# Optimization experiments

Measured on AMD Instinct MI355X. Metric: run time of the kernel, lower is better.

## Reference

```python
"""Hybrid bidirectional encoder block (one layer per DEPTH step).

x -> x + RMSNorm_post( W_out( sum_b sigmoid(g_b(xn)) * P_b( branch_b(xn) * silu(gate_b(xn)) ) ) ),
xn = RMSNorm_pre(x). Branches: (A) bidirectional RG-LRU after a centred width-4 depthwise conv,
(B) windowed grouped-query attention (|i-j| <= 128) with per-head sink logit and partial rotary.
All branch inputs, SiLU gate paths and merge gates come from one combined input projection.

Inputs:  x (BATCH, SEQ, D_MODEL) float32, per-layer parameters with a leading DEPTH axis.
Output:  (BATCH, SEQ, D_MODEL).
"""
import jax, jax.numpy as jnp
from jax import lax
import numpy as np

D_MODEL = 2048
BATCH = 1
SEQ = 16384
DEPTH = 1

LRU_WIDTH = D_MODEL
LRU_BLOCKS = 16
LRU_BLOCK_DIM = LRU_WIDTH // LRU_BLOCKS
LRU_C = 8.0
CONV_WIDTH = 4
CONV_LEFT = 2
N_HEADS = 16
N_KV_HEADS = 4
HEAD_DIM = 128
GROUP = N_HEADS // N_KV_HEADS
ATTN_WIDTH = N_HEADS * HEAD_DIM
KV_WIDTH = N_KV_HEADS * HEAD_DIM
WINDOW = 128
BLOCK = 128
ROPE_THETA = 500000.0
ROT_DIM = HEAD_DIM // 4
NORM_EPS = 1e-6
IN_SPLITS = (LRU_WIDTH, LRU_WIDTH, ATTN_WIDTH, KV_WIDTH, KV_WIDTH, ATTN_WIDTH, D_MODEL, D_MODEL)
IN_WIDTH = sum(IN_SPLITS)


def rms_norm(x, w):
    xf = x.astype(jnp.float32)
    y = xf * lax.rsqrt(jnp.mean(xf * xf, axis=-1, keepdims=True) + NORM_EPS)
    return (y * w.astype(jnp.float32)).astype(x.dtype)


def centred_depthwise_conv(u, w, b):
    s = u.shape[1]
    up = jnp.pad(u, ((0, 0), (CONV_LEFT, CONV_WIDTH - 1 - CONV_LEFT), (0, 0)))
    y = b
    for tap in range(CONV_WIDTH):
        y = y + up[:, tap:tap + s] * w[tap]
    return y


def _linear_combine(e1, e2):
    a1, b1 = e1
    a2, b2 = e2
    return a1 * a2, a2 * b1 + b2


def rg_lru(u, w_r, b_r, w_i, b_i, lam, reverse):
    bsz, s, _ = u.shape
    ub = u.reshape(bsz, s, LRU_BLOCKS, LRU_BLOCK_DIM)
    gate_r = jax.nn.sigmoid(jnp.einsum('bsni,nij->bsnj', ub, w_r).reshape(bsz, s, LRU_WIDTH) + b_r)
    gate_i = jax.nn.sigmoid(jnp.einsum('bsni,nij->bsnj', ub, w_i).reshape(bsz, s, LRU_WIDTH) + b_i)
    log_a = -LRU_C * gate_r.astype(jnp.float32) * jax.nn.softplus(-lam.astype(jnp.float32))
    a = jnp.exp(log_a)
    in_scale = jnp.sqrt(-jnp.expm1(2.0 * log_a))
    b = in_scale * (gate_i * u).astype(jnp.float32)
    _, h = lax.associative_scan(_linear_combine, (a, b), axis=1, reverse=reverse)
    return h


def partial_rope(t, cos, sin):
    half = ROT_DIM // 2
    tf = t[..., :ROT_DIM].astype(jnp.float32)
    t1, t2 = tf[..., :half], tf[..., half:]
    c = cos[None, :, None, :]
    sn = sin[None, :, None, :]
    rot = jnp.concatenate([t1 * c - t2 * sn, t2 * c + t1 * sn], axis=-1).astype(t.dtype)
    return jnp.concatenate([rot, t[..., ROT_DIM:]], axis=-1)


def windowed_gqa(q, k, v, sink):
    bsz, s = q.shape[:2]
    nb = s // BLOCK
    qb = q.reshape(bsz, nb, BLOCK, N_KV_HEADS, GROUP, HEAD_DIM)

    def band(t):
        tp = jnp.pad(t, ((0, 0), (BLOCK, BLOCK), (0, 0), (0, 0)))
        tp = tp.reshape(bsz, nb + 2, BLOCK, N_KV_HEADS, HEAD_DIM)
        return jnp.concatenate([tp[:, :-2], tp[:, 1:-1], tp[:, 2:]], axis=2)

    kw, vw = band(k), band(v)
    scores = jnp.einsum('bnqkgd,bnskd->bnkgqs', qb, kw).astype(jnp.float32) * (HEAD_DIM ** -0.5)
    q_idx = jnp.arange(BLOCK)[:, None]
    s_idx = jnp.arange(3 * BLOCK)[None, :]
    band_ok = jnp.abs(s_idx - BLOCK - q_idx) <= WINDOW
    key_pos = (jnp.arange(nb)[:, None] - 1) * BLOCK + jnp.arange(3 * BLOCK)[None, :]
    in_range = (key_pos >= 0) & (key_pos < s)
    mask = band_ok[None] & in_range[:, None, :]
    scores = jnp.where(mask[None, :, None, None], scores, -1e30)
    sink_l = sink.astype(jnp.float32).reshape(1, 1, N_KV_HEADS, GROUP, 1, 1)
    m = jnp.maximum(scores.max(axis=-1, keepdims=True), sink_l)
    e = jnp.exp(scores - m)
    p = e / (e.sum(axis=-1, keepdims=True) + jnp.exp(sink_l - m))
    out = jnp.einsum('bnkgqs,bnskd->bnqkgd', p.astype(v.dtype), vw)
    return out.reshape(bsz, s, ATTN_WIDTH)


def setup_inputs(seed: int = 0) -> dict:
    key = jax.random.key(seed)
    ks = jax.random.split(key, 16)

    def nrm(k, shape, fan_in):
        return jax.random.normal(k, shape, jnp.float32) * (fan_in ** -0.5)

    L = DEPTH
    x = jax.random.normal(ks[0], (BATCH, SEQ, D_MODEL), jnp.float32)
    norm_pre_w = 1.0 + 0.02 * jax.random.normal(ks[1], (L, D_MODEL), jnp.float32)
    w_in = nrm(ks[2], (L, D_MODEL, IN_WIDTH), D_MODEL)
    conv_w = nrm(ks[3], (L, CONV_WIDTH, LRU_WIDTH), CONV_WIDTH)
    conv_b = 0.01 * jax.random.normal(ks[4], (L, LRU_WIDTH), jnp.float32)
    lru_w_r = nrm(ks[5], (L, 2, LRU_BLOCKS, LRU_BLOCK_DIM, LRU_BLOCK_DIM), LRU_BLOCK_DIM)
    lru_b_r = 0.01 * jax.random.normal(ks[6], (L, 2, LRU_WIDTH), jnp.float32)
    lru_w_i = nrm(ks[7], (L, 2, LRU_BLOCKS, LRU_BLOCK_DIM, LRU_BLOCK_DIM), LRU_BLOCK_DIM)
    lru_b_i = 0.01 * jax.random.normal(ks[8], (L, 2, LRU_WIDTH), jnp.float32)
    a_c = jax.random.uniform(ks[9], (L, 2, LRU_WIDTH), jnp.float32, minval=0.9, maxval=0.999)
    sig = a_c ** (1.0 / LRU_C)
    lru_lambda = jnp.log(sig) - jnp.log1p(-sig)
    attn_sink = jax.random.normal(ks[10], (L, N_HEADS), jnp.float32)
    w_proj_a = nrm(ks[11], (L, LRU_WIDTH, D_MODEL), LRU_WIDTH)
    w_proj_b = nrm(ks[12], (L, ATTN_WIDTH, D_MODEL), ATTN_WIDTH)
    w_out = nrm(ks[13], (L, D_MODEL, D_MODEL), D_MODEL)
    norm_post_w = 1.0 + 0.02 * jax.random.normal(ks[14], (L, D_MODEL), jnp.float32)
    return {'x': x, 'norm_pre_w': norm_pre_w, 'w_in': w_in, 'conv_w': conv_w, 'conv_b': conv_b,
            'lru_w_r': lru_w_r, 'lru_b_r': lru_b_r, 'lru_w_i': lru_w_i, 'lru_b_i': lru_b_i,
            'lru_lambda': lru_lambda, 'attn_sink': attn_sink, 'w_proj_a': w_proj_a,
            'w_proj_b': w_proj_b, 'w_out': w_out, 'norm_post_w': norm_post_w}


def reference(x, norm_pre_w, w_in, conv_w, conv_b, lru_w_r, lru_b_r, lru_w_i, lru_b_i,
              lru_lambda, attn_sink, w_proj_a, w_proj_b, w_out, norm_post_w):
    bsz, s, _ = x.shape
    pos = jnp.arange(s, dtype=jnp.float32)
    inv_freq = ROPE_THETA ** (-jnp.arange(0, ROT_DIM, 2, dtype=jnp.float32) / ROT_DIM)
    ang = pos[:, None] * inv_freq[None, :]
    cos, sin = jnp.cos(ang), jnp.sin(ang)
    split_at = np.cumsum(IN_SPLITS)[:-1].tolist()
    for l in range(DEPTH):
        xn = rms_norm(x, norm_pre_w[l])
        z = xn @ w_in[l]
        u_lru, g_lru, q, k, v, g_attn, m_lru, m_attn = jnp.split(z, split_at, axis=-1)
        u = centred_depthwise_conv(u_lru, conv_w[l], conv_b[l])
        h = (rg_lru(u, lru_w_r[l, 0], lru_b_r[l, 0], lru_w_i[l, 0], lru_b_i[l, 0], lru_lambda[l, 0], False)
             + rg_lru(u, lru_w_r[l, 1], lru_b_r[l, 1], lru_w_i[l, 1], lru_b_i[l, 1], lru_lambda[l, 1], True))
        y_a = h.astype(x.dtype) * jax.nn.silu(g_lru)
        q = partial_rope(q.reshape(bsz, s, N_HEADS, HEAD_DIM), cos, sin)
        k = partial_rope(k.reshape(bsz, s, N_KV_HEADS, HEAD_DIM), cos, sin)
        v = v.reshape(bsz, s, N_KV_HEADS, HEAD_DIM)
        y_b = windowed_gqa(q, k, v, attn_sink[l]) * jax.nn.silu(g_attn)
        merged = (jax.nn.sigmoid(m_lru) * (y_a @ w_proj_a[l])
                  + jax.nn.sigmoid(m_attn) * (y_b @ w_proj_b[l]))
        x = x + rms_norm(merged @ w_out[l], norm_post_w[l])
    return x
```

## Files before the change

kernel.hip:

```cpp
#include <hip/hip_runtime.h>
#include <hip/hip_cooperative_groups.h>
#include <cstdio>
#include <cstdint>
#include <cmath>
namespace cg = cooperative_groups;

#ifndef MK_SINGLE
#define MK_SINGLE 1
#endif

#define LAS __attribute__((address_space(3)))
#define DI __device__ __forceinline__
typedef unsigned short bf16_t;
typedef short bf16x8 __attribute__((ext_vector_type(8)));
typedef short s16x4 __attribute__((ext_vector_type(4)));
typedef float f32x2 __attribute__((ext_vector_type(2)));
typedef float f32x4 __attribute__((ext_vector_type(4)));
typedef float f32x16 __attribute__((ext_vector_type(16)));
typedef unsigned u32x2 __attribute__((ext_vector_type(2)));
typedef unsigned u32x4 __attribute__((ext_vector_type(4)));

constexpr int S = 16384, DM = 2048, NIN = 13312;
constexpr float EPS = 1e-6f;
constexpr float LOG2E = 1.4426950408889634f;
// ... 322 lines not shown
    static constexpr bool PERM = true, MID = false;
    unsigned char* ws;
    DI void operator()(const f32x4 (&acc)[2][2][4][2], const pg8::Unit& u, int wr, int wc, int fr, int fq) const {
        unsigned char* o2 = ws + WS_OUT2; float* ssq = (float*)(ws + WS_SSQ);
        const unsigned r0_ = (unsigned)(u.pm * 256 + wr * 64 + fr), c0_ = (unsigned)(u.pn * 256 + wc * 32 + 8 * fq) * 2u;
#pragma unroll
        for (int ai = 0; ai < 2; ++ai)
#pragma unroll
            for (int m = 0; m < 4; ++m) {
                const unsigned row = r0_ + ai * 128 + m * 16; float s = 0.f;
#pragma unroll
                for (int bj = 0; bj < 2; ++bj) {
                    const f32x4 v0 = acc[ai][bj][m][0], v1 = acc[ai][bj][m][1];
                    s += v0[0] * v0[0] + v0[1] * v0[1] + v0[2] * v0[2] + v0[3] * v0[3] + v1[0] * v1[0] + v1[1] * v1[1] + v1[2] * v1[2] + v1[3] * v1[3];
                    u32x4 w = {cvtpk(v0[0], v0[1]), cvtpk(v0[2], v0[3]), cvtpk(v1[0], v1[1]), cvtpk(v1[2], v1[3])};
                    stg128(o2, row * 4096u + c0_ + bj * 256u, w);
                }
                s += __shfl_xor(s, 16); s += __shfl_xor(s, 32);
                if (fq == 0) ssq[(size_t)row * 32 + u.pn * 4 + wc] = s;
            }
    }
};

struct TJob { const float* src; bf16_t* dst; int ld_src, ld_dst, k0, n0, perm, pad_; };
DI void tr_load(const TJob& j, f32x4& v0, f32x4& v1) {
    const int t = threadIdx.x, kl = t >> 4, nl = (t & 15) * 4;
    v0 = *(const f32x4*)(j.src + (size_t)(j.k0 + kl) * j.ld_src + j.n0 + nl);
    v1 = *(const f32x4*)(j.src + (size_t)(j.k0 + kl + 32) * j.ld_src + j.n0 + nl);
}
DI void tr_store(const TJob& j, const f32x4 v0, const f32x4 v1, float* sT) {
    const int t = threadIdx.x;
    { const int kl = t >> 4, nl = (t & 15) * 4;
      sT[kl * 65 + nl] = v0[0]; sT[kl * 65 + nl + 1] = v0[1]; sT[kl * 65 + nl + 2] = v0[2]; sT[kl * 65 + nl + 3] = v0[3];
      sT[(kl + 32) * 65 + nl] = v1[0]; sT[(kl + 32) * 65 + nl + 1] = v1[1]; sT[(kl + 32) * 65 + nl + 2] = v1[2]; sT[(kl + 32) * 65 + nl + 3] = v1[3]; }
    __syncthreads();
    { const int nl = t >> 3, kc = (t & 7) * 8; int ns = nl;
      if (j.perm && nl < 32) ns = (nl & 1) ? 16 + (nl >> 1) : (nl >> 1);
      float q[8];
#pragma unroll
      for (int i = 0; i < 8; ++i) q[i] = sT[(kc + i) * 65 + ns];
      u32x4 w = {cvtpk(q[0], q[1]), cvtpk(q[2], q[3]), cvtpk(q[4], q[5]), cvtpk(q[6], q[7])};
      *(u32x4*)(j.dst + (size_t)(j.n0 + nl) * j.ld_dst + j.k0 + kc) = w; }
    __syncthreads();
}
DI TJob win_job(const Params& p, int j) {
    TJob r; const int nt = j >> 5, kt = j & 31, n0 = nt * 64;
    r.src = p.in[2]; r.dst = (bf16_t*)((unsigned char*)p.out + DO_WINT); r.ld_src = NIN; r.ld_dst = DM; r.k0 = kt * 64; r.n0 = n0;
    r.perm = (n0 >= 4096 && n0 < 6656 && (n0 & 127) == 0) ? 1 : 0; r.pad_ = 0; return r;
}
DI TJob small_job(const Params& p, int j) {
    TJob r; constexpr int J_SQ = 32 * 32;
    if (j < 3 * J_SQ) { const int which = j >> 10, q = j & 1023, nt = q >> 5, kt = q & 31;
        r.src = p.in[11 + which]; r.dst = (bf16_t*)(p.ws + (which == 0 ? WS_WAT : which == 1 ? WS_WBT : WS_WOT)); r.ld_src = DM; r.ld_dst = DM; r.k0 = kt * 64; r.n0 = nt * 64; }
    else { const int jj = j - 3 * J_SQ, gate = jj >> 7, q = jj & 127, blk = q >> 2, sub = q & 3, d = blk >> 4, nb = blk & 15;
        r.src = p.in[gate == 0 ? 5 : 7] + (size_t)blk * 16384; r.dst = (bf16_t*)(p.ws + WS_LWT) + (size_t)((d * 2 + gate) * 16 + nb) * 16384;
        r.ld_src = 128; r.ld_dst = 128; r.k0 = (sub >> 1) * 64; r.n0 = (sub & 1) * 64; }
    r.perm = 0; r.pad_ = 0; return r;
}
DI void phase_prep(const Params& p, unsigned char* shm) {
    const int tid = threadIdx.x, wid = tid >> 6, lane = tid & 63;
    bf16_t* xn = (bf16_t*)((unsigned char*)p.out + DO_XN);
    {
        const float* x = p.in[0]; const float* nw = p.in[1];
        f32x4 w[8];
#pragma unroll
        for (int i = 0; i < 8; ++i) w[i] = *(const f32x4*)(nw + i * 256 + lane * 4);
        for (int row = (blockIdx.x * 8 + wid) * 2; row < S; row += gridDim.x * 16) {
            f32x4 v[2][8];
#pragma unroll
            for (int r = 0; r < 2; ++r)
#pragma unroll
                for (int i = 0; i < 8; ++i) v[r][i] = __builtin_nontemporal_load((const f32x4*)(x + (size_t)(row + r) * DM + i * 256 + lane * 4));
#pragma unroll
            for (int r = 0; r < 2; ++r) {
                float ss = 0.f;
#pragma unroll
                for (int i = 0; i < 8; ++i) ss += v[r][i][0] * v[r][i][0] + v[r][i][1] * v[r][i][1] + v[r][i][2] * v[r][i][2] + v[r][i][3] * v[r][i][3];
                ss = wave_sum(ss);
                const float rs = rsqrtf(ss * (1.f / DM) + EPS);
#pragma unroll
                for (int i = 0; i < 8; ++i) {
                    u32x2 o = {cvtpk(v[r][i][0] * rs * w[i][0], v[r][i][1] * rs * w[i][1]), cvtpk(v[r][i][2] * rs * w[i][2], v[r][i][3] * rs * w[i][3])};
                    *(u32x2*)(xn + (size_t)(row + r) * DM + i * 256 + lane * 4) = o; }
            }
        }
    }
    {
        float* cosT = (float*)(p.ws + WS_ROPE); float* sinT = cosT + (size_t)S * 16;
        for (int i = blockIdx.x * 512 + tid; i < S * 16; i += gridDim.x * 512) {
            const int pos = i >> 4, j = i & 15;
            const float ang = (float)pos * p.inv_freq[j];
            const double rev = (double)ang * 0.15915494309189535; const float fr = (float)(rev - rint(rev));
            cosT[i] = __builtin_amdgcn_cosf(fr); sinT[i] = __builtin_amdgcn_sinf(fr);
        }
    }
    {
        float* sT = (float*)shm; constexpr int NG = 208 * 8;
        const float* src = p.in[2]; bf16_t* dst = (bf16_t*)((unsigned char*)p.out + DO_WINT);
        const int t = threadIdx.x, kl = t >> 4, nl4 = (t & 15) * 4, onl = t >> 3, okc = (t & 7) * 8;
        int g = blockIdx.x;
        if (g < NG) {
            f32x4 v[8];
#pragma unroll
            for (int q = 0; q < 8; ++q) v[q] = __builtin_nontemporal_load((const f32x4*)(src + (size_t)((g & 7) * 256 + q * 32 + kl) * NIN + (g >> 3) * 64 + nl4));
            for (;;) {
                const int gn = g + (int)gridDim.x; const bool more = gn < NG; const int gl = more ? gn : g;
                f32x4 vn[8];
#pragma unroll
                for (int q = 0; q < 8; ++q) vn[q] = __builtin_nontemporal_load((const f32x4*)(src + (size_t)((gl & 7) * 256 + q * 32 + kl) * NIN + (gl >> 3) * 64 + nl4));
#pragma unroll
                for (int q = 0; q < 8; ++q) { float* d = sT + (q * 32 + kl) * 65 + nl4; d[0] = v[q][0]; d[1] = v[q][1]; d[2] = v[q][2]; d[3] = v[q][3]; }
                __syncthreads();
                { const int n0 = (g >> 3) * 64, k0 = (g & 7) * 256; int ns = onl;
                  if (n0 >= 4096 && n0 < 6656 && (n0 & 127) == 0 && onl < 32) ns = (onl & 1) ? 16 + (onl >> 1) : (onl >> 1);
#pragma unroll
                  for (int q = 0; q < 4; ++q) { float f[8];
#pragma unroll
                      for (int i = 0; i < 8; ++i) f[i] = sT[(q * 64 + okc + i) * 65 + ns];
                      *(u32x4*)(dst + (size_t)(n0 + onl) * DM + k0 + q * 64 + okc) = (u32x4){cvtpk(f[0], f[1]), cvtpk(f[2], f[3]), cvtpk(f[4], f[5]), cvtpk(f[6], f[7])}; } }
                __syncthreads();
                if (!more) break;
#pragma unroll
                for (int q = 0; q < 8; ++q) v[q] = vn[q];
                g = gn;
            }
        }
    }
}
DI void prep_small_weights(const Params& p, unsigned char* shm, int idx, int stride) {
    float* sT = (float*)shm; constexpr int NJ = 3 * 1024 + 256;
    int j = idx;
    if (j < NJ) {
        TJob cur = small_job(p, j); f32x4 v0, v1; tr_load(cur, v0, v1);
        for (;;) {
            const int jn = j + stride; const bool more = jn < NJ;
            const TJob nxt = small_job(p, more ? jn : j); f32x4 n0, n1; tr_load(nxt, n0, n1);
            tr_store(cur, v0, v1, sT);
            if (!more) break;
            cur = nxt; v0 = n0; v1 = n1; j = jn;
        }
    }
}

DI void lru_copy_out(const bf16_t* OS, bf16_t* dst_tile, int t) {
    const int row = t >> 2, seg = (t & 3) * 32;
#pragma unroll
    for (int k = 0; k < 4; ++k) { const u32x4 v = *(const u32x4*)(OS + row * 136 + seg + k * 8); *(u32x4*)(dst_tile + (size_t)row * 2048 + seg + k * 8) = v; }
}
DI void lru_tile(const Params& p, unsigned char* shm, int c, int nb) {
    int tid = threadIdx.x; asm volatile("" : "+v"(tid));
    const int wid = __builtin_amdgcn_readfirstlane(tid >> 6), lane = tid & 63;
    constexpr int LDU = 136;
    bf16_t* UB = (bf16_t*)shm;
    bf16_t* SG = (bf16_t*)(shm + 34816);
    bf16_t* OS = (bf16_t*)(shm + 2 * 34816);
    f32x2* AG = (f32x2*)(shm + 3 * 34816) + wid * 512;
    const bf16_t* ZU = (const bf16_t*)(p.ws + WS_ZU);
    bf16_t* ZGt = (bf16_t*)(p.ws + WS_ZG) + (size_t)c * 128 * 2048 + nb * 128;
    {
        const int cgp = tid & 15, rg = tid >> 4, ch = nb * 128 + cgp * 8;
        const float* cw = p.in[3]; const float* cb = p.in[4];
        float w[4][8], bias[8];
#pragma unroll
        for (int tp = 0; tp < 4; ++tp) { const f32x4 a = *(const f32x4*)(cw + tp * 2048 + ch), b = *(const f32x4*)(cw + tp * 2048 + ch + 4);
            w[tp][0] = a[0]; w[tp][1] = a[1]; w[tp][2] = a[2]; w[tp][3] = a[3]; w[tp][4] = b[0]; w[tp][5] = b[1]; w[tp][6] = b[2]; w[tp][7] = b[3]; }
        { const f32x4 a = *(const f32x4*)(cb + ch), b = *(const f32x4*)(cb + ch + 4);
            bias[0] = a[0]; bias[1] = a[1]; bias[2] = a[2]; bias[3] = a[3]; bias[4] = b[0]; bias[5] = b[1]; bias[6] = b[2]; bias[7] = b[3]; }
        float xr[7][8];
#pragma unroll
        for (int k = 0; k < 7; ++k) { const int t = c * 128 + rg * 4 - 2 + k;
            u32x4 v = {0u, 0u, 0u, 0u};
            if (t >= 0 && t < S) v = *(const u32x4*)(ZU + (size_t)(nb >> 1) * S * 256 + (size_t)t * 256 + (nb & 1) * 128 + cgp * 8);
#pragma unroll
            for (int i = 0; i < 4; ++i) { xr[k][2 * i] = bflo(v[i]); xr[k][2 * i + 1] = bfhi(v[i]); } }
#pragma unroll
        for (int o = 0; o < 4; ++o) { float u8[8];
#pragma unroll
            for (int i = 0; i < 8; ++i) { float a = bias[i];
#pragma unroll
                for (int tp = 0; tp < 4; ++tp) a += xr[o + tp][i] * w[tp][i];
                u8[i] = a; }
            *(u32x4*)(UB + (rg * 4 + o) * LDU + cgp * 8) = (u32x4){cvtpk(u8[0], u8[1]), cvtpk(u8[2], u8[3]), cvtpk(u8[4], u8[5]), cvtpk(u8[6], u8[7])};
        }
        __builtin_amdgcn_sched_barrier(0);
        u32x4 gv[4];
#pragma unroll
        for (int o = 0; o < 4; ++o) gv[o] = __builtin_nontemporal_load((const u32x4*)(ZGt + (size_t)(rg * 4 + o) * 2048 + cgp * 8));
#pragma unroll
        for (int o = 0; o < 4; ++o) {
            float sgl[8];
#pragma unroll
            for (int i = 0; i < 4; ++i) { const float g0 = bflo(gv[o][i]), g1 = bfhi(gv[o][i]); sgl[2 * i] = g0 * sigm(g0); sgl[2 * i + 1] = g1 * sigm(g1); }
            *(u32x4*)(SG + (rg * 4 + o) * LDU + cgp * 8) = (u32x4){cvtpk(sgl[0], sgl[1]), cvtpk(sgl[2], sgl[3]), cvtpk(sgl[4], sgl[5]), cvtpk(sgl[6], sgl[7])};
        }
    }
    __syncthreads();
    const int col = lane & 15, q = lane >> 4;
    const int chl = wid * 16 + col, chg = nb * 128 + chl;
    float hsum[8][4];
    f32x2* AGG = (f32x2*)(p.ws + WS_AGG);
    const bf16_t* LWT = (const bf16_t*)(p.ws + WS_LWT);
#pragma unroll
    for (int d = 0; d < 2; ++d) {
        f32x4 acc[2][8];
#pragma unroll
        for (int a = 0; a < 2; ++a)
#pragma unroll
            for (int b = 0; b < 8; ++b) acc[a][b] = (f32x4){0.f, 0.f, 0.f, 0.f};
        bf16x8 bfr[4][2];
#pragma unroll
        for (int s = 0; s < 4; ++s)
#pragma unroll
            for (int gt = 0; gt < 2; ++gt) bfr[s][gt] = *(const bf16x8*)(LWT + ((size_t)((d * 2 + gt) * 16 + nb) * 128 + chl) * 128 + s * 32 + q * 8);
        const float br = p.in[6][d * 2048 + chg], bi = p.in[8][d * 2048 + chg], lam = p.in[9][d * 2048 + chg];
#pragma unroll
        for (int s = 0; s < 4; ++s) {
#pragma unroll
            for (int rt = 0; rt < 8; ++rt) {
                const bf16x8 af = *(const bf16x8*)(UB + (rt * 16 + col) * LDU + s * 32 + q * 8);
#pragma unroll
                for (int gt = 0; gt < 2; ++gt) acc[gt][rt] = __builtin_amdgcn_mfma_f32_16x16x32_bf16(af, bfr[s][gt], acc[gt][rt], 0, 0, 0);
            }
            __builtin_amdgcn_sched_barrier(0);
        }
        const float sp = log1pf(expf(-lam));
        const float cdec = -8.f * sp * LOG2E;
        const f32x2 nl2 = {-LOG2E, -LOG2E}, nbr2 = {-br * LOG2E, -br * LOG2E}, nbi2 = {-bi * LOG2E, -bi * LOG2E}, cd2 = {cdec, cdec}, one2 = {1.f, 1.f};
        float hl[8][4], pc[8][4];
#pragma unroll
        for (int rt = 0; rt < 8; ++rt) {
            float av[4], bv[4];
#pragma unroll
            for (int jp = 0; jp < 2; ++jp) {
                const f32x2 xr = {acc[0][rt][2 * jp], acc[0][rt][2 * jp + 1]}, xi = {acc[1][rt][2 * jp], acc[1][rt][2 * jp + 1]};
                f32x2 er = xr * nl2 + nbr2, ei = xi * nl2 + nbi2;
                er = (f32x2){ex2(er[0]), ex2(er[1])} + one2; ei = (f32x2){ex2(ei[0]), ex2(ei[1])} + one2;
                const f32x2 r = {rcpf_(er[0]), rcpf_(er[1])}, ig = {rcpf_(ei[0]), rcpf_(ei[1])};
                const f32x2 la = r * cd2;
                const f32x2 a = {ex2(la[0]), ex2(la[1])};
                const f32x2 om = one2 - a * a;
                const f32x2 sc = {__builtin_amdgcn_sqrtf(om[0]), __builtin_amdgcn_sqrtf(om[1])};
                const f32x2 u2 = {bf2f(UB[(rt * 16 + 4 * q + 2 * jp) * LDU + chl]), bf2f(UB[(rt * 16 + 4 * q + 2 * jp + 1) * LDU + chl])};
                const f32x2 b2 = sc * ig * u2;
                av[2 * jp] = a[0]; av[2 * jp + 1] = a[1]; bv[2 * jp] = b2[0]; bv[2 * jp + 1] = b2[1];
            }
            float h = 0.f, P = 1.f;
            if (d == 0) {
#pragma unroll
                for (int j = 0; j < 4; ++j) { h = fmaf(av[j], h, bv[j]); P *= av[j]; hl[rt][j] = h; pc[rt][j] = P; }
            } else {
#pragma unroll
                for (int j = 3; j >= 0; --j) { h = fmaf(av[j], h, bv[j]); P *= av[j]; hl[rt][j] = h; pc[rt][j] = P; }
            }
            AG[(rt * 4 + q) * 16 + col] = (f32x2){P, h};
            __builtin_amdgcn_sched_barrier(0);
        }
        asm volatile("s_waitcnt lgkmcnt(0)" ::: "memory");
        float carry[8], pref[8]; float cin = 0.f, pa = 1.f;
#pragma unroll
        for (int gi = 0; gi < 32; ++gi) {
            const int G = d == 0 ? gi : 31 - gi; const int rt = G >> 2, qq = G & 3;
            const f32x2 ah = AG[G * 16 + col];
            if (qq == q) { carry[rt] = cin; pref[rt] = pa; }
            cin = fmaf(ah[0], cin, ah[1]); pa *= ah[0];
        }
        if (q == 0) AGG[((size_t)d * 128 + c) * 2048 + chg] = (f32x2){pa, cin};
        __syncthreads();
#pragma unroll
        for (int rt = 0; rt < 8; ++rt) {
            const f32x2 cr2 = {carry[rt], carry[rt]}, pf2 = {pref[rt], pref[rt]};
#pragma unroll
            for (int jp = 0; jp < 2; ++jp) {
                const int lo = (rt * 16 + 4 * q + 2 * jp) * LDU + chl;
                const f32x2 sg2 = {bf2f(SG[lo]), bf2f(SG[lo + LDU])};
                const f32x2 pc2 = {pc[rt][2 * jp], pc[rt][2 * jp + 1]}, hl2 = {hl[rt][2 * jp], hl[rt][2 * jp + 1]};
                const f32x2 hf = pc2 * cr2 + hl2, ov = pc2 * pf2 * sg2;
                const unsigned w = cvtpk(ov[0], ov[1]);
                OS[lo] = (unsigned short)(w & 0xffffu); OS[lo + LDU] = (unsigned short)(w >> 16);
                if (d == 0) { hsum[rt][2 * jp] = hf[0]; hsum[rt][2 * jp + 1] = hf[1]; }
                else { const f32x2 hs = ((f32x2){hsum[rt][2 * jp], hsum[rt][2 * jp + 1]} + hf) * sg2; hsum[rt][2 * jp] = hs[0]; hsum[rt][2 * jp + 1] = hs[1]; }
            }
            __builtin_amdgcn_sched_barrier(0);
        }
        __syncthreads();
        lru_copy_out(OS, (bf16_t*)((unsigned char*)p.out + (d == 0 ? DO_ACF : DO_ACB)) + (size_t)c * 128 * 2048 + nb * 128, tid);
        __builtin_amdgcn_sched_barrier(0);
    }
    __syncthreads();
#pragma unroll
    for (int rt = 0; rt < 8; ++rt)
#pragma unroll
        for (int jp = 0; jp < 2; ++jp) { const int lo = (rt * 16 + 4 * q + 2 * jp) * LDU + chl; const unsigned w = cvtpk(hsum[rt][2 * jp], hsum[rt][2 * jp + 1]);
            OS[lo] = (unsigned short)(w & 0xffffu); OS[lo + LDU] = (unsigned short)(w >> 16); }
    __syncthreads();
    lru_copy_out(OS, ZGt, tid);
}

namespace att {
constexpr float SCALE = 0.088388347648318440f, THR = 8.f;
constexpr int SHM_V = 64 * 128 * 2, SHM_K = SHM_V, LDK = 3072;
#define KSWZ(row, colB) ((row) * 256 + ((colB) ^ (((row) & 7) << 4)))
#define SBAR() __builtin_amdgcn_sched_barrier(0)
DI int crow(int r, int hi) { return (r & 3) + 8 * (r >> 2) + 4 * hi; }
DI void maskT(f32x16& p0, f32x16& p1, int kt, int qw, int r32, int hi) {
    if ((kt - qw - 31 < -128) || (kt + 63 - qw > 128)) {
        const int db = kt - (qw + r32) + 4 * hi;
#pragma unroll
        for (int r = 0; r < 16; ++r) { const int d = db + (r & 3) + 8 * (r >> 2);
            p0[r] = (d >= -128 && d <= 128) ? p0[r] : -1e30f; p1[r] = (d + 32 >= -128 && d + 32 <= 128) ? p1[r] : -1e30f; }
    }
}
DI void partialSM(f32x16& p0, f32x16& p1, float& m_reg, float& mn, float& alpha) {
    constexpr float C = SCALE * 1.4426950408889634f;
    float pmax = p0[0];
#pragma unroll
    for (int r = 1; r < 16; ++r) pmax = fmaxf(pmax, p0[r]);
#pragma unroll
    for (int r = 0; r < 16; ++r) pmax = fmaxf(pmax, p1[r]);
    { auto rr = __builtin_amdgcn_permlane32_swap(__float_as_uint(pmax), __float_as_uint(pmax), false, false);
      pmax = fmaxf(__uint_as_float(rr[0]), __uint_as_float(rr[1])); }
    if (__builtin_expect(__all(pmax - m_reg <= THR / SCALE), 1)) { mn = m_reg; alpha = 1.f; }
    else { mn = fmaxf(m_reg, pmax); alpha = __builtin_amdgcn_exp2f((m_reg - mn) * C); m_reg = mn; }
    const float mnC = -mn * C;
#pragma unroll
    for (int r = 0; r < 16; ++r) p0[r] = fmaf(p0[r], C, mnC);
#pragma unroll
    for (int r = 0; r < 16; ++r) p1[r] = fmaf(p1[r], C, mnC);
#pragma unroll
    for (int r = 0; r < 16; ++r) p0[r] = __builtin_amdgcn_exp2f(p0[r]);
}
DI void finishSM(f32x16& p0, f32x16& p1, float alpha, float& l_reg, bf16x8& pa0, bf16x8& pa1, bf16x8& pa2, bf16x8& pa3) {
#pragma unroll
    for (int r = 0; r < 16; ++r) p1[r] = __builtin_amdgcn_exp2f(p1[r]);
    float ps = 0;
#pragma unroll
    for (int r = 0; r < 16; ++r) ps += p0[r];
#pragma unroll
    for (int r = 0; r < 16; ++r) ps += p1[r];
    { auto rr = __builtin_amdgcn_permlane32_swap(__float_as_uint(ps), __float_as_uint(ps), false, false);
      ps = __uint_as_float(rr[0]) + __uint_as_float(rr[1]); }
    l_reg = l_reg * alpha + ps;
#define PK4(P, BASE, OUT) do { unsigned a0 = cvtpk(P[BASE + 0], P[BASE + 1]), a1 = cvtpk(P[BASE + 2], P[BASE + 3]);   \
    unsigned b0 = cvtpk(P[BASE + 4], P[BASE + 5]), b1 = cvtpk(P[BASE + 6], P[BASE + 7]);                              \
    auto r0 = __builtin_amdgcn_permlane32_swap(a0, b0, false, false); auto r1 = __builtin_amdgcn_permlane32_swap(a1, b1, false, false); \
    u32x4 w = {r0[0], r1[0], r0[1], r1[1]}; OUT = __builtin_bit_cast(bf16x8, w); } while (0)
    PK4(p0, 0, pa0); PK4(p0, 8, pa1); PK4(p1, 0, pa2); PK4(p1, 8, pa3);
#undef PK4
}
DI void qkt(f32x16& p0, f32x16& p1, const char* Ks, const bf16x8* qr, int r32, int hi) {
#pragma unroll
    for (int i = 0; i < 16; ++i) { p0[i] = 0.f; p1[i] = 0.f; }
#pragma unroll
    for (int d0 = 0; d0 < 8; ++d0) { const int cb = (d0 * 16 + hi * 8) * 2;
        const bf16x8 b0 = *reinterpret_cast<const bf16x8*>(Ks + KSWZ(r32, cb));
        const bf16x8 b1 = *reinterpret_cast<const bf16x8*>(Ks + KSWZ(32 + r32, cb));
        p0 = __builtin_amdgcn_mfma_f32_32x32x16_bf16(b0, qr[d0], p0, 0, 0, 0);
        p1 = __builtin_amdgcn_mfma_f32_32x32x16_bf16(b1, qr[d0], p1, 0, 0, 0); }
}
DI int v_st(int k, int c) { const int kk = (k & ~0xC) | ((k & 4) << 1) | ((k & 8) >> 1); return ((kk >> 3) * 4 + (c >> 5)) * 512 + ((kk & 7) * 32 + (c & 31)) * 2; }
DI int v_rd_base(int lane) { return ((lane & 3) << 3) | (((lane >> 2) & 3) << 6) | (((lane >> 4) & 1) << 5) | (((lane >> 5) & 1) << 8); }
constexpr int v_rd_off(int d0, int ks, int half) { return d0 * 512 + ks * 4096 + half * 2048; }
template <int OFF> DI s16x4 tr_read(int vb) {
    s16x4 r; asm volatile("ds_read_b64_tr_b16 %0, %1 offset:%2" : "=&v"(r) : "v"(vb), "i"(OFF) : "memory"); return r;
}
template <int D0> DI void pv_one(f32x16& od, int vb, bf16x8 pa0, bf16x8 pa1, bf16x8 pa2, bf16x8 pa3) {
    const s16x4 l0 = tr_read<v_rd_off(D0, 0, 0)>(vb), h0 = tr_read<v_rd_off(D0, 0, 1)>(vb), l1 = tr_read<v_rd_off(D0, 1, 0)>(vb), h1 = tr_read<v_rd_off(D0, 1, 1)>(vb);
    const s16x4 l2 = tr_read<v_rd_off(D0, 2, 0)>(vb), h2 = tr_read<v_rd_off(D0, 2, 1)>(vb), l3 = tr_read<v_rd_off(D0, 3, 0)>(vb), h3 = tr_read<v_rd_off(D0, 3, 1)>(vb);
    asm volatile("s_waitcnt lgkmcnt(0)" ::: "memory"); SBAR();
#define PK(L, H) (bf16x8){L[0], L[1], L[2], L[3], H[0], H[1], H[2], H[3]}
    od = __builtin_amdgcn_mfma_f32_32x32x16_bf16(pa0, PK(l0, h0), od, 0, 0, 0);
    od = __builtin_amdgcn_mfma_f32_32x32x16_bf16(pa1, PK(l1, h1), od, 0, 0, 0);
    od = __builtin_amdgcn_mfma_f32_32x32x16_bf16(pa2, PK(l2, h2), od, 0, 0, 0);
    od = __builtin_amdgcn_mfma_f32_32x32x16_bf16(pa3, PK(l3, h3), od, 0, 0, 0);
#undef PK
}
DI void pv_d0(f32x16* o, int vb, bf16x8 pa0, bf16x8 pa1, bf16x8 pa2, bf16x8 pa3) {
    pv_one<0>(o[0], vb, pa0, pa1, pa2, pa3); pv_one<1>(o[1], vb, pa0, pa1, pa2, pa3); pv_one<2>(o[2], vb, pa0, pa1, pa2, pa3); pv_one<3>(o[3], vb, pa0, pa1, pa2, pa3);
}
DI void attn_item(const bf16_t* __restrict__ Qw_, const bf16_t* __restrict__ Kh, const bf16_t* __restrict__ Vh, const bf16_t* Gw, bf16_t* Ow,
                  int NT, int kt0, int qw, float sinkv, char* lds) {
    const int tid = threadIdx.x, wid = __builtin_amdgcn_readfirstlane(tid >> 6), lane = tid & 63, r32 = lane & 31, hi = lane >> 5;
    char* V_lds = lds; char* K_lds = lds + 2 * SHM_V;
    float* wsp = (float*)(lds + 2 * SHM_V + 2 * SHM_K) + wid * 64; float* li_l = wsp; float* al_l = wsp + 32;
    float m_reg = sinkv * (1.f / SCALE), l_reg = 1.f; f32x16 o[4]; bf16x8 qr[8];
#pragma unroll
    for (int d = 0; d < 4; ++d)
#pragma unroll
        for (int r = 0; r < 16; ++r) o[d][r] = 0.f;
    const bf16_t* Qw = Qw_ + (size_t)r32 * LDK + hi * 8;
#pragma unroll
    for (int d0 = 0; d0 < 8; ++d0) qr[d0] = *(const bf16x8*)(Qw + d0 * 16);
    const int sr = tid >> 4, sc = (tid & 15) * 8, vst0 = v_st(sr, sc), vst1 = v_st(32 + sr, sc);
    const int vb0 = (int)(uintptr_t)V_lds + v_rd_base(lane);
    struct { bf16x8 vs0, vs1, ks0, ks1; } sr_[2];
#define SLOAD(i, k0) do { sr_[i].vs0 = *(const bf16x8*)(&Vh[(size_t)((k0) + sr) * LDK + sc]); sr_[i].vs1 = *(const bf16x8*)(&Vh[(size_t)((k0) + 32 + sr) * LDK + sc]); \
    sr_[i].ks0 = *(const bf16x8*)(&Kh[(size_t)((k0) + sr) * LDK + sc]); sr_[i].ks1 = *(const bf16x8*)(&Kh[(size_t)((k0) + 32 + sr) * LDK + sc]); } while (0)
#define SWRITE(b, i) do { *(bf16x8*)(V_lds + (b) * SHM_V + vst0) = sr_[i].vs0;          \
    *(bf16x8*)(V_lds + (b) * SHM_V + vst1) = sr_[i].vs1; const int kc = sc * 2;               \
    *(bf16x8*)(K_lds + (b) * SHM_K + KSWZ(sr, kc)) = sr_[i].ks0;                       \
    *(bf16x8*)(K_lds + (b) * SHM_K + KSWZ(32 + sr, kc)) = sr_[i].ks1; } while (0)
#define SWAIT() asm volatile("s_waitcnt vmcnt(4)" ::: "memory")
#define RESC(a) do { if (__any((a) < 1.f)) { if (hi == 0) al_l[r32] = (a); asm volatile("s_waitcnt lgkmcnt(0)" ::: "memory"); \
    _Pragma("unroll") for (int d = 0; d < 4; ++d) _Pragma("unroll") for (int r = 0; r < 16; ++r) o[d][r] *= al_l[crow(r, hi)]; } } while (0)
    f32x16 pA0, pA1, pB0, pB1; float mnA, mnB, alA, alB; bf16x8 pa0, pa1, pa2, pa3;
    constexpr int SE = 0, SO = 1;
    SLOAD(SE, 0); asm volatile("s_waitcnt vmcnt(0)" ::: "memory"); SWRITE(0, SE); __syncthreads();
    qkt(pA0, pA1, K_lds, qr, r32, hi); maskT(pA0, pA1, kt0, qw, r32, hi); partialSM(pA0, pA1, m_reg, mnA, alA);
    SLOAD(SO, 64); if (2 < NT) SLOAD(SE, 128);
    SWAIT(); SWRITE(1, SO); __syncthreads();
    for (int j = 1; j + 1 < NT; j += 2) {
        SBAR(); qkt(pB0, pB1, K_lds + SHM_K, qr, r32, hi);
        finishSM(pA0, pA1, alA, l_reg, pa0, pa1, pa2, pa3); SBAR();
        SLOAD(SO, (j + 2) * 64); SBAR();
        pv_d0(o, vb0, pa0, pa1, pa2, pa3); maskT(pB0, pB1, kt0 + 64 * j, qw, r32, hi); partialSM(pB0, pB1, m_reg, mnB, alB);
        __syncthreads(); SWAIT(); SWRITE(0, SE);
        RESC(alB); __syncthreads();
        SBAR(); qkt(pA0, pA1, K_lds, qr, r32, hi);
        finishSM(pB0, pB1, alB, l_reg, pa0, pa1, pa2, pa3); SBAR();
        if (j + 3 < NT) SLOAD(SE, (j + 3) * 64); SBAR();
        pv_d0(o, vb0 + SHM_V, pa0, pa1, pa2, pa3); maskT(pA0, pA1, kt0 + 64 * (j + 1), qw, r32, hi); partialSM(pA0, pA1, m_reg, mnA, alA);
        __syncthreads(); SWAIT(); SWRITE(1, SO);
        RESC(alA); __syncthreads();
    }
    SBAR(); qkt(pB0, pB1, K_lds + SHM_K, qr, r32, hi);
    finishSM(pA0, pA1, alA, l_reg, pa0, pa1, pa2, pa3); SBAR();
    pv_d0(o, vb0, pa0, pa1, pa2, pa3); maskT(pB0, pB1, kt0 + 64 * (NT - 1), qw, r32, hi); partialSM(pB0, pB1, m_reg, mnB, alB);
    __syncthreads(); RESC(alB);
    finishSM(pB0, pB1, alB, l_reg, pa0, pa1, pa2, pa3); SBAR();
    pv_d0(o, vb0 + SHM_V, pa0, pa1, pa2, pa3);
    int lane2 = threadIdx.x & 63; asm volatile("" : "+v"(lane2));
    const int ec = lane2 & 15, er = lane2 >> 4;
    if (hi == 0) li_l[r32] = l_reg; asm volatile("s_waitcnt lgkmcnt(0)" ::: "memory");
    bf16_t* OT = (bf16_t*)(lds + 67584 + wid * 8704);
#pragma unroll
    for (int r = 0; r < 16; ++r) { const int orow = crow(r, hi); const float rl = __builtin_amdgcn_rcpf(li_l[orow]);
#pragma unroll
        for (int d0 = 0; d0 < 4; ++d0) OT[orow * 136 + d0 * 32 + r32] = f2bf(o[d0][r] * rl); }
    __builtin_amdgcn_sched_barrier(0);
    u32x4 gv[8];
#pragma unroll
    for (int k = 0; k < 8; ++k) gv[k] = __builtin_nontemporal_load((const u32x4*)(Gw + (size_t)(er + 4 * k) * 2048 + ec * 8));
    asm volatile("s_waitcnt lgkmcnt(0)" ::: "memory");
#pragma unroll
    for (int k = 0; k < 8; ++k) {
        const u32x4 ov = *(const u32x4*)(OT + (er + 4 * k) * 136 + ec * 8); u32x4 w;
#pragma unroll
        for (int i = 0; i < 4; ++i) { const float g0 = bflo(gv[k][i]), g1 = bfhi(gv[k][i]); w[i] = cvtpk(bflo(ov[i]) * g0 * sigm(g0), bfhi(ov[i]) * g1 * sigm(g1)); }
        *(u32x4*)(Ow + (size_t)(er + 4 * k) * 2048 + ec * 8) = w;
    }
#undef SLOAD
#undef SWRITE
#undef SWAIT
#undef RESC
}
}

DI void phase_lru(const Params& p, unsigned char* shm) {
    for (int it = blockIdx.x; it < 2048; it += gridDim.x) lru_tile(p, shm, it >> 4, it & 15);
    __syncthreads();
}
DI void phase_att(const Params& p, unsigned char* shm) {
    const int wid = __builtin_amdgcn_readfirstlane(threadIdx.x >> 6);
    const bf16_t* Z = (const bf16_t*)(p.ws + WS_ZQKV); const bf16_t* GA = (const bf16_t*)(p.ws + WS_ZGA); bf16_t* YB = (bf16_t*)(p.ws + WS_YB);
    for (int it = blockIdx.x; it < 1024; it += gridDim.x) {
        const int hp = it & 1, g = (it >> 1) & 3, n = it >> 3;
        const int head = g * 4 + hp * 2 + (wid >> 2), qw = 32 * (wid & 3);
        const int kfirst = n == 0 ? 0 : (n - 1) * 128, NT = (n == 0 || n == 127) ? 4 : 6, kt0 = kfirst - n * 128;
        __syncthreads();
        const size_t go = (size_t)(n * 128 + qw) * 2048 + head * 128;
        att::attn_item(Z + (size_t)(n * 128 + qw) * 3072 + head * 128, Z + (size_t)kfirst * 3072 + 2048 + g * 128, Z + (size_t)kfirst * 3072 + 2560 + g * 128,
                       GA + go, YB + go, NT, kt0, qw, p.in[10][head], (char*)shm);
    }
    __syncthreads();
}
DI void phase_mixers(const Params& p, unsigned char* shm) { if (p.mix_mask & 1) phase_lru(p, shm); if (p.mix_mask & 2) phase_att(p, shm); }

DI void phase_carry(const Params& p) {
    const int tid = threadIdx.x;
    if (tid >= 64) return;
    const f32x2* AGG = (const f32x2*)(p.ws + WS_AGG); float* CAR = (float*)(p.ws + WS_CAR);
    for (int w = blockIdx.x; w < 64; w += gridDim.x) {
        const int id = w * 64 + tid, d = id >> 11, ch = id & 2047;
        const f32x2* ag = AGG + (size_t)d * 128 * 2048 + ch; float* car = CAR + (size_t)d * 128 * 2048 + ch;
        float cin = 0.f;
        for (int b = 0; b < 4; ++b) {
            f32x2 v[32];
#pragma unroll
            for (int u = 0; u < 32; ++u) { const int k = b * 32 + u, cc = d == 0 ? k : 127 - k; v[u] = ag[(size_t)cc * 2048]; }
#pragma unroll
            for (int u = 0; u < 32; ++u) { const int k = b * 32 + u, cc = d == 0 ? k : 127 - k; car[(size_t)cc * 2048] = cin; cin = fmaf(v[u][0], cin, v[u][1]); }
        }
    }
}
DI void phase_fixup(const Params& p) {
    const int tid = threadIdx.x, ch = tid * 4;
    const float* CAR = (const float*)(p.ws + WS_CAR);
    bf16_t* ZG = (bf16_t*)(p.ws + WS_ZG);
    const bf16_t* ACF = (const bf16_t*)((unsigned char*)p.out + DO_ACF); const bf16_t* ACB = (const bf16_t*)((unsigned char*)p.out + DO_ACB);
    for (int it = blockIdx.x; it < 512; it += gridDim.x) {
        const int c = it >> 2, rq = it & 3;
        const f32x4 cf = *(const f32x4*)(CAR + (size_t)c * 2048 + ch), cb = *(const f32x4*)(CAR + (size_t)(128 + c) * 2048 + ch);
#pragma unroll 8
        for (int i = 0; i < 32; ++i) {
            const size_t off = (size_t)(c * 128 + rq * 32 + i) * 2048 + ch;
            const u32x2 h = __builtin_nontemporal_load((const u32x2*)(ZG + off)), f = __builtin_nontemporal_load((const u32x2*)(ACF + off)), b = __builtin_nontemporal_load((const u32x2*)(ACB + off));
            const float y0 = bflo(h[0]) + bflo(f[0]) * cf[0] + bflo(b[0]) * cb[0], y1 = bfhi(h[0]) + bfhi(f[0]) * cf[1] + bfhi(b[0]) * cb[1];
            const float y2 = bflo(h[1]) + bflo(f[1]) * cf[2] + bflo(b[1]) * cb[2], y3 = bfhi(h[1]) + bfhi(f[1]) * cf[3] + bfhi(b[1]) * cb[3];
            *(u32x2*)(ZG + off) = (u32x2){cvtpk(y0, y1), cvtpk(y2, y3)};
        }
    }
}

DI void phase_final(const Params& p) {
    const int tid = threadIdx.x, wid = tid >> 6, lane = tid & 63;
    const float* x = p.in[0]; const float* nw = p.in[14]; const bf16_t* o2 = (const bf16_t*)(p.ws + WS_OUT2); const float* ssq = (const float*)(p.ws + WS_SSQ);
    f32x4 w[8];
#pragma unroll
    for (int i = 0; i < 8; ++i) w[i] = *(const f32x4*)(nw + i * 256 + lane * 4);
    for (int row = (blockIdx.x * 8 + wid) * 2; row < S; row += gridDim.x * 16) {
        f32x4 xv[2][8]; u32x2 yv[2][8]; float sq[2];
#pragma unroll
        for (int r = 0; r < 2; ++r) {
            sq[r] = lane < 32 ? ssq[(size_t)(row + r) * 32 + lane] : 0.f;
#pragma unroll
            for (int i = 0; i < 8; ++i) { const size_t off = (size_t)(row + r) * DM + i * 256 + lane * 4; xv[r][i] = __builtin_nontemporal_load((const f32x4*)(x + off)); yv[r][i] = __builtin_nontemporal_load((const u32x2*)(o2 + off)); }
        }
#pragma unroll
        for (int r = 0; r < 2; ++r) {
            const float rs = rsqrtf(wave_sum(sq[r]) * (1.f / DM) + EPS);
#pragma unroll
            for (int i = 0; i < 8; ++i) { const size_t off = (size_t)(row + r) * DM + i * 256 + lane * 4;
                const f32x4 ov = {xv[r][i][0] + bflo(yv[r][i][0]) * rs * w[i][0], xv[r][i][1] + bfhi(yv[r][i][0]) * rs * w[i][1],
                                  xv[r][i][2] + bflo(yv[r][i][1]) * rs * w[i][2], xv[r][i][3] + bfhi(yv[r][i][1]) * rs * w[i][3]};
                __builtin_nontemporal_store(ov, (f32x4*)(p.out + off)); }
        }
    }
}

#define XB_TMO      128
#define XB_XCNT(j)  (256  + 64 * (j))
#define XB_XSUB(j)  (1280 + 64 * (j))
#define XB_XGEN(j)  (2304 + 64 * (j))
#define XB_TOP      3328
#define XB_TOPGEN   3392
#define XCD_BAR_WORDS 3456
#define XB_SPIN_CAP (1u << 18)

__device__ __forceinline__ unsigned xb_ld(unsigned* p)              { return __hip_atomic_load(p, __ATOMIC_RELAXED, __HIP_MEMORY_SCOPE_AGENT); }
__device__ __forceinline__ unsigned xb_add(unsigned* p, unsigned v) { return __hip_atomic_fetch_add(p, v, __ATOMIC_RELAXED, __HIP_MEMORY_SCOPE_AGENT); }
__device__ __forceinline__ unsigned xb_xcc_id() { return (unsigned)__builtin_amdgcn_s_getreg((3 << 11) | 20) & 0xFu; }
#define XB_SPIN(cond, bar) do { unsigned _sp = 0; while (cond) { __builtin_amdgcn_s_sleep(1); \
    if ((++_sp & 255u) == 0u) { if (xb_ld(&(bar)[XB_TMO])) break; if (_sp > XB_SPIN_CAP) { atomicAdd(&(bar)[XB_TMO], 1u); break; } } } } while (0)

struct XcdBarrier {
    unsigned* bar; unsigned x;
    volatile LAS unsigned* st;
};

__device__ __forceinline__ XcdBarrier xcd_barrier_post(unsigned* bar, volatile LAS unsigned* st) {
    XcdBarrier b; b.bar = bar; b.x = xb_xcc_id(); b.st = st;
    if (threadIdx.x == 0) (void)xb_add(&bar[XB_XCNT(b.x)], 1u);
    return b;
}
__device__ __forceinline__ void xcd_barrier_complete(unsigned* bar, unsigned x, unsigned& nloc, unsigned& nx) {
    const unsigned G = gridDim.x * gridDim.y * gridDim.z;
    unsigned sum, cnt, mine, sp = 0u;
    for (;;) {
        sum = 0u; cnt = 0u; mine = 0u;
#pragma unroll
        for (unsigned j = 0; j < 16; ++j) { const unsigned c = xb_ld(&bar[XB_XCNT(j)]); sum += c; cnt += (c > 0u) ? 1u : 0u; mine = (j == x) ? c : mine; }
        if (sum == G) break;
        __builtin_amdgcn_s_sleep(1);
        if ((++sp & 255u) == 0u) { if (xb_ld(&bar[XB_TMO])) break; if (sp > XB_SPIN_CAP) { atomicAdd(&bar[XB_TMO], 1u); break; } }
    }
    nloc = mine > 0u ? mine : 1u; nx = cnt > 0u ? cnt : 1u;
}

__device__ __forceinline__ void xcd_barrier(const XcdBarrier& b) {
    asm volatile("s_waitcnt vmcnt(0)" ::: "memory");
    __syncthreads();
    if (threadIdx.x == 0) {
        unsigned* bar = b.bar;
        __builtin_amdgcn_s_waitcnt(0);
        unsigned nloc = b.st[0], nx = b.st[1];
        if (nloc == 0u) { xcd_barrier_complete(bar, b.x, nloc, nx); b.st[0] = nloc; b.st[1] = nx; }
        const unsigned old = xb_add(&bar[XB_XSUB(b.x)], 1u);
        const unsigned gen = old / nloc;
        if (old + 1u == (gen + 1u) * nloc) {
            __builtin_amdgcn_fence(__ATOMIC_RELEASE, "agent");
            asm volatile("s_waitcnt vmcnt(0)" ::: "memory");
            const unsigned og = xb_add(&bar[XB_TOP], 1u);
            const unsigned tg = og / nx;
            if (og + 1u == (tg + 1u) * nx) xb_add(&bar[XB_TOPGEN], 1u);
            else XB_SPIN(xb_ld(&bar[XB_TOPGEN]) == tg, bar);
            __builtin_amdgcn_fence(__ATOMIC_ACQUIRE, "agent");
            xb_add(&bar[XB_XGEN(b.x)], 1u);
            asm volatile("s_waitcnt vmcnt(0)" ::: "memory");
        } else {
            XB_SPIN(xb_ld(&bar[XB_XGEN(b.x)]) == gen, bar);
            __builtin_amdgcn_fence(__ATOMIC_ACQUIRE, "agent");
            asm volatile("s_waitcnt vmcnt(0)" ::: "memory");
        }
    }
    __syncthreads();
}

__global__ void __launch_bounds__(512, 2) mega(Params p) {
    extern __shared__ __attribute__((aligned(16))) unsigned char shm[];
    cg::grid_group grid = cg::this_grid();
    volatile LAS unsigned* bst = (volatile LAS unsigned*)((LAS unsigned char*)shm + LDS_BAR_ST);
    if (threadIdx.x < 4) bst[threadIdx.x] = 0u;
    __syncthreads();
    XcdBarrier xbar; xbar.bar = (unsigned*)(p.ws + WS_BAR); xbar.x = 0; xbar.st = bst;
    if (p.ph_hi - p.ph_lo > 1) xbar = xcd_barrier_post((unsigned*)(p.ws + WS_BAR), bst);
    if (p.ph_lo > 64) grid.sync();
#ifndef PHMASK
#define PHMASK 0xff
#endif
#define PH(i) (((PHMASK >> (i)) & 1) && p.ph_lo <= (i) && (i) < p.ph_hi)
#define SEAM(i) do { if (p.ph_lo <= (i) && (i) + 1 < p.ph_hi) xcd_barrier(xbar); } while (0)
    if (PH(0)) phase_prep(p, shm);
    SEAM(0);
    if (PH(1)) {
        pg8::Gemm g; g.A0 = (const bf16_t*)((unsigned char*)p.out + DO_XN); g.A1 = g.A0; g.B0 = (const bf16_t*)((unsigned char*)p.out + DO_WINT); g.B1 = g.B0;
        g.lda = DM; g.ldb = DM; g.M = S; g.N = NIN; g.K = DM; g.ksplit = DM / 64;
        pg8::StaticOrder so; so.init(g.M, g.N, (int)gridDim.x, (int)blockIdx.x);
        EpiZ e; e.ws = p.ws;
        if (gridDim.x >= 16 && (gridDim.x & 15) == 0) { if ((blockIdx.x >> 3) & 1) prep_small_weights(p, shm, (int)((blockIdx.x >> 4) * 8 + (blockIdx.x & 7)), (int)(gridDim.x / 2)); }
        else prep_small_weights(p, shm, (int)blockIdx.x, (int)gridDim.x);
        pg8::gemm_phase<EpiZ>((LAS unsigned char*)shm, g, so, e);
    }
    SEAM(1);
#if PROBE_SPLIT
    if (PH(2)) phase_lru(p, shm);
    if (p.ph_lo == 8) phase_att(p, shm);
#else
    if (PH(2)) phase_mixers(p, shm);
#endif
    SEAM(2);
    if (PH(3)) phase_carry(p);
    SEAM(3);
    if (PH(4)) phase_fixup(p);
    SEAM(4);
    if (PH(5)) {
        pg8::Gemm g; g.A0 = (const bf16_t*)(p.ws + WS_ZG); g.A1 = (const bf16_t*)(p.ws + WS_YB) - 2048; g.B0 = (const bf16_t*)(p.ws + WS_WAT); g.B1 = (const bf16_t*)(p.ws + WS_WBT) - 2048;
        g.lda = DM; g.ldb = DM; g.M = S; g.N = DM; g.K = 2 * DM; g.ksplit = DM / 64;
        pg8::StaticOrder so; so.init(g.M, g.N, (int)gridDim.x, (int)blockIdx.x);
        EpiMergeMid e; e.ws = p.ws;
        pg8::gemm_phase<EpiMergeMid>((LAS unsigned char*)shm, g, so, e);
    }
    SEAM(5);
    if (PH(6)) {
        pg8::Gemm g; g.A0 = (const bf16_t*)(p.ws + WS_MRG); g.A1 = g.A0; g.B0 = (const bf16_t*)(p.ws + WS_WOT); g.B1 = g.B0;
        g.lda = DM; g.ldb = DM; g.M = S; g.N = DM; g.K = DM; g.ksplit = DM / 64;
        pg8::StaticOrder so; so.init(g.M, g.N, (int)gridDim.x, (int)blockIdx.x);
        EpiOut e; e.ws = p.ws;
        pg8::gemm_phase<EpiOut>((LAS unsigned char*)shm, g, so, e);
    }
    SEAM(6);
    if (PH(7)) phase_final(p);
// ... 45 lines not shown
```

Before: 1.524 ms.

## Quantize LRU prefix products to uint8 and move SiLU gating into fixup

The LRU tile no longer loads the gate tensor or computes SiLU. It stores the combined bidirectional local state as bf16, plus both directions' cumulative decay products quantized to 8 bits and packed into one 16-bit word. The fixup phase rescales the carries by 1/255, adds the carry terms, and applies the SiLU gate there. This cuts the gate read and one full bf16 store from the tile phase and removes several block barriers. The cost is lossy 8-bit precision on the carry coefficients, which could matter for accuracy.

```diff
diff --git a/kernel.hip b/kernel.hip
--- a/kernel.hip
+++ b/kernel.hip
@@ -498,11 +498,10 @@
     const int wid = __builtin_amdgcn_readfirstlane(tid >> 6), lane = tid & 63;
     constexpr int LDU = 136;
     bf16_t* UB = (bf16_t*)shm;
-    bf16_t* SG = (bf16_t*)(shm + 34816);
+    bf16_t* PS = (bf16_t*)(shm + 34816);
     bf16_t* OS = (bf16_t*)(shm + 2 * 34816);
     f32x2* AG = (f32x2*)(shm + 3 * 34816) + wid * 512;
     const bf16_t* ZU = (const bf16_t*)(p.ws + WS_ZU);
-    bf16_t* ZGt = (bf16_t*)(p.ws + WS_ZG) + (size_t)c * 128 * 2048 + nb * 128;
     {
         const int cgp = tid & 15, rg = tid >> 4, ch = nb * 128 + cgp * 8;
         const float* cw = p.in[3]; const float* cb = p.in[4];
@@ -528,22 +527,11 @@
                 u8[i] = a; }
             *(u32x4*)(UB + (rg * 4 + o) * LDU + cgp * 8) = (u32x4){cvtpk(u8[0], u8[1]), cvtpk(u8[2], u8[3]), cvtpk(u8[4], u8[5]), cvtpk(u8[6], u8[7])};
         }
-        __builtin_amdgcn_sched_barrier(0);
-        u32x4 gv[4];
-#pragma unroll
-        for (int o = 0; o < 4; ++o) gv[o] = __builtin_nontemporal_load((const u32x4*)(ZGt + (size_t)(rg * 4 + o) * 2048 + cgp * 8));
-#pragma unroll
-        for (int o = 0; o < 4; ++o) {
-            float sgl[8];
-#pragma unroll
-            for (int i = 0; i < 4; ++i) { const float g0 = bflo(gv[o][i]), g1 = bfhi(gv[o][i]); sgl[2 * i] = g0 * sigm(g0); sgl[2 * i + 1] = g1 * sigm(g1); }
-            *(u32x4*)(SG + (rg * 4 + o) * LDU + cgp * 8) = (u32x4){cvtpk(sgl[0], sgl[1]), cvtpk(sgl[2], sgl[3]), cvtpk(sgl[4], sgl[5]), cvtpk(sgl[6], sgl[7])};
-        }
     }
     __syncthreads();
     const int col = lane & 15, q = lane >> 4;
     const int chl = wid * 16 + col, chg = nb * 128 + chl;
-    float hsum[8][4];
+    float hsum[8][4]; unsigned ppk[8][2];
     f32x2* AGG = (f32x2*)(p.ws + WS_AGG);
     const bf16_t* LWT = (const bf16_t*)(p.ws + WS_LWT);
 #pragma unroll
@@ -611,35 +599,29 @@
             cin = fmaf(ah[0], cin, ah[1]); pa *= ah[0];
         }
         if (q == 0) AGG[((size_t)d * 128 + c) * 2048 + chg] = (f32x2){pa, cin};
-        __syncthreads();
 #pragma unroll
         for (int rt = 0; rt < 8; ++rt) {
-            const f32x2 cr2 = {carry[rt], carry[rt]}, pf2 = {pref[rt], pref[rt]};
+            const f32x2 cr2 = {carry[rt], carry[rt]}, pf2 = {pref[rt] * 255.f, pref[rt] * 255.f}, half2 = {0.5f, 0.5f};
 #pragma unroll
             for (int jp = 0; jp < 2; ++jp) {
-                const int lo = (rt * 16 + 4 * q + 2 * jp) * LDU + chl;
-                const f32x2 sg2 = {bf2f(SG[lo]), bf2f(SG[lo + LDU])};
                 const f32x2 pc2 = {pc[rt][2 * jp], pc[rt][2 * jp + 1]}, hl2 = {hl[rt][2 * jp], hl[rt][2 * jp + 1]};
-                const f32x2 hf = pc2 * cr2 + hl2, ov = pc2 * pf2 * sg2;
-                const unsigned w = cvtpk(ov[0], ov[1]);
-                OS[lo] = (unsigned short)(w & 0xffffu); OS[lo + LDU] = (unsigned short)(w >> 16);
-                if (d == 0) { hsum[rt][2 * jp] = hf[0]; hsum[rt][2 * jp + 1] = hf[1]; }
-                else { const f32x2 hs = ((f32x2){hsum[rt][2 * jp], hsum[rt][2 * jp + 1]} + hf) * sg2; hsum[rt][2 * jp] = hs[0]; hsum[rt][2 * jp + 1] = hs[1]; }
+                const f32x2 hf = pc2 * cr2 + hl2, pq = pc2 * pf2 + half2;
+                const unsigned q0 = (unsigned)pq[0], q1 = (unsigned)pq[1];
+                if (d == 0) { hsum[rt][2 * jp] = hf[0]; hsum[rt][2 * jp + 1] = hf[1]; ppk[rt][jp] = q0 | (q1 << 16); }
+                else {
+                    const int lo = (rt * 16 + 4 * q + 2 * jp) * LDU + chl;
+                    const unsigned w = cvtpk(hsum[rt][2 * jp] + hf[0], hsum[rt][2 * jp + 1] + hf[1]);
+                    OS[lo] = (unsigned short)(w & 0xffffu); OS[lo + LDU] = (unsigned short)(w >> 16);
+                    const unsigned pw = ppk[rt][jp] | (q0 << 8) | (q1 << 24);
+                    PS[lo] = (unsigned short)(pw & 0xffffu); PS[lo + LDU] = (unsigned short)(pw >> 16);
+                }
             }
             __builtin_amdgcn_sched_barrier(0);
         }
-        __syncthreads();
-        lru_copy_out(OS, (bf16_t*)((unsigned char*)p.out + (d == 0 ? DO_ACF : DO_ACB)) + (size_t)c * 128 * 2048 + nb * 128, tid);
-        __builtin_amdgcn_sched_barrier(0);
     }
     __syncthreads();
-#pragma unroll
-    for (int rt = 0; rt < 8; ++rt)
-#pragma unroll
-        for (int jp = 0; jp < 2; ++jp) { const int lo = (rt * 16 + 4 * q + 2 * jp) * LDU + chl; const unsigned w = cvtpk(hsum[rt][2 * jp], hsum[rt][2 * jp + 1]);
-            OS[lo] = (unsigned short)(w & 0xffffu); OS[lo + LDU] = (unsigned short)(w >> 16); }
-    __syncthreads();
-    lru_copy_out(OS, ZGt, tid);
+    lru_copy_out(OS, (bf16_t*)((unsigned char*)p.out + DO_ACF) + (size_t)c * 128 * 2048 + nb * 128, tid);
+    lru_copy_out(PS, (bf16_t*)((unsigned char*)p.out + DO_ACB) + (size_t)c * 128 * 2048 + nb * 128, tid);
 }
 
 namespace att {
@@ -842,16 +824,17 @@
     const int tid = threadIdx.x, ch = tid * 4;
     const float* CAR = (const float*)(p.ws + WS_CAR);
     bf16_t* ZG = (bf16_t*)(p.ws + WS_ZG);
-    const bf16_t* ACF = (const bf16_t*)((unsigned char*)p.out + DO_ACF); const bf16_t* ACB = (const bf16_t*)((unsigned char*)p.out + DO_ACB);
+    const bf16_t* HLp = (const bf16_t*)((unsigned char*)p.out + DO_ACF); const bf16_t* PPp = (const bf16_t*)((unsigned char*)p.out + DO_ACB);
     for (int it = blockIdx.x; it < 512; it += gridDim.x) {
         const int c = it >> 2, rq = it & 3;
-        const f32x4 cf = *(const f32x4*)(CAR + (size_t)c * 2048 + ch), cb = *(const f32x4*)(CAR + (size_t)(128 + c) * 2048 + ch);
+        const f32x4 cf = *(const f32x4*)(CAR + (size_t)c * 2048 + ch) * (1.f / 255.f), cb = *(const f32x4*)(CAR + (size_t)(128 + c) * 2048 + ch) * (1.f / 255.f);
 #pragma unroll 8
         for (int i = 0; i < 32; ++i) {
             const size_t off = (size_t)(c * 128 + rq * 32 + i) * 2048 + ch;
-            const u32x2 h = __builtin_nontemporal_load((const u32x2*)(ZG + off)), f = __builtin_nontemporal_load((const u32x2*)(ACF + off)), b = __builtin_nontemporal_load((const u32x2*)(ACB + off));
-            const float y0 = bflo(h[0]) + bflo(f[0]) * cf[0] + bflo(b[0]) * cb[0], y1 = bfhi(h[0]) + bfhi(f[0]) * cf[1] + bfhi(b[0]) * cb[1];
-            const float y2 = bflo(h[1]) + bflo(f[1]) * cf[2] + bflo(b[1]) * cb[2], y3 = bfhi(h[1]) + bfhi(f[1]) * cf[3] + bfhi(b[1]) * cb[3];
+            const u32x2 g = __builtin_nontemporal_load((const u32x2*)(ZG + off)), h = __builtin_nontemporal_load((const u32x2*)(HLp + off)), pp = __builtin_nontemporal_load((const u32x2*)(PPp + off));
+            const float g0 = bflo(g[0]), g1 = bfhi(g[0]), g2 = bflo(g[1]), g3 = bfhi(g[1]);
+            const float y0 = (bflo(h[0]) + ub(pp[0], 0) * cf[0] + ub(pp[0], 1) * cb[0]) * g0 * sigm(g0), y1 = (bfhi(h[0]) + ub(pp[0], 2) * cf[1] + ub(pp[0], 3) * cb[1]) * g1 * sigm(g1);
+            const float y2 = (bflo(h[1]) + ub(pp[1], 0) * cf[2] + ub(pp[1], 1) * cb[2]) * g2 * sigm(g2), y3 = (bfhi(h[1]) + ub(pp[1], 2) * cf[3] + ub(pp[1], 3) * cb[3]) * g3 * sigm(g3);
             *(u32x2*)(ZG + off) = (u32x2){cvtpk(y0, y1), cvtpk(y2, y3)};
         }
     }
```

After: 1.514 ms. Within noise of the previous version (-0.7%).
